# Performance work log

Hardware: AMD Instinct MI355X
Metric: run time of the kernel (lower is better)

## Reference

```python
"""Hybrid bidirectional encoder layer with parallel head groups (2-D neighbourhood attention heads + bidirectional order-2 Hyena long-convolution channel groups), post-LayerNorm with DeepNorm residual scaling, and a gated ConvFFN channel mixer. The same weights are applied to two request batches.

Inputs:  x_prompt (BATCH, SEQ, D_MODEL), x_sample (DEC_BATCH, DEC_SEQ, D_MODEL), per-layer weights stacked on a leading DEPTH axis.
Outputs: (y_prompt (BATCH, SEQ, D_MODEL), y_sample (DEC_BATCH, DEC_SEQ, D_MODEL)).
"""
import math
import jax, jax.numpy as jnp
from jax import lax
import numpy as np

D_MODEL = 1024
BATCH = 16
SEQ = 2048
DEPTH = 1
DEC_BATCH = 4
DEC_SEQ = 4096

GRID_W = 64
MIX_WIDTH = D_MODEL
ATTN_WIDTH = D_MODEL // 2
HYENA_WIDTH = MIX_WIDTH - ATTN_WIDTH
HEAD_DIM = 64
N_ATTN_HEADS = ATTN_WIDTH // HEAD_DIM
NA_ROWS_MAX = 8
NA_COLS = 16
HYENA_ORDER = 2
N_FILTERS = HYENA_ORDER - 1
FILTER_EMB = 33
FILTER_HIDDEN = 64
FILTER_INNER = 2
DECAY_TARGET = 1e-2
FAST_DECAY_PCT = 0.3
SLOW_DECAY_PCT = 1.5
MAX_DECAY = math.log(DECAY_TARGET) / FAST_DECAY_PCT
MIN_DECAY = math.log(DECAY_TARGET) / SLOW_DECAY_PCT
SHORT_CONV = 3
D_FF = 2816
FFN_CONV = 3
ALPHA = (2 * DEPTH) ** 0.25
BETA = (8 * DEPTH) ** -0.25
LN_EPS = 1e-5
RMS_EPS = 1e-6


def _layer_norm(x, g, b):
    x32 = x.astype(jnp.float32)
    mu = jnp.mean(x32, -1, keepdims=True)
    var = jnp.mean(jnp.square(x32 - mu), -1, keepdims=True)
    y = (x32 - mu) * lax.rsqrt(var + LN_EPS)
    return (y * g.astype(jnp.float32) + b.astype(jnp.float32)).astype(x.dtype)


def _rms_norm(x, g):
    x32 = x.astype(jnp.float32)
    y = x32 * lax.rsqrt(jnp.mean(jnp.square(x32), -1, keepdims=True) + RMS_EPS)
    return (y * g.astype(jnp.float32)).astype(x.dtype)


def _dwconv3(u, w, b):
    up = jnp.pad(u, ((0, 0), (1, 1), (0, 0)))
    return up[:, :-2] * w[0] + up[:, 1:-1] * w[1] + up[:, 2:] * w[2] + b


def _neighbourhood_attention(q, k, v, rpb):
    bsz, seq_len, _ = q.shape
    rows = seq_len // GRID_W
    kr = min(NA_ROWS_MAX, rows)
    shp = (bsz, rows, GRID_W, N_ATTN_HEADS, HEAD_DIM)
    q = q.reshape(shp) * (HEAD_DIM ** -0.5)
    k = k.reshape(shp)
    v = v.reshape(shp)
    r = np.arange(rows)
    row_idx = np.clip(r - kr // 2, 0, rows - kr)[:, None] + np.arange(kr)[None, :]
    c = np.arange(GRID_W)
    col_start = np.clip(c - NA_COLS // 2, 0, GRID_W - NA_COLS)
    col_mask = (c[None, :] >= col_start[:, None]) & (c[None, :] < col_start[:, None] + NA_COLS)
    dr = (row_idx - r[:, None]) + (NA_ROWS_MAX - 1)
    dc = np.clip(c[None, :] - c[:, None], -(NA_COLS - 1), NA_COLS - 1) + (NA_COLS - 1)
    bias = rpb[:, dr[:, None, :, None], dc[None, :, None, :]]
    k_blk = jnp.take(k, row_idx, axis=1)
    v_blk = jnp.take(v, row_idx, axis=1)
    s = jnp.einsum("brqhd,brikhd->bhrqik", q, k_blk).astype(jnp.float32)
    s = jnp.where(col_mask[None, None, None, :, None, :], s + bias.astype(jnp.float32)[None], -jnp.inf)
    p = jax.nn.softmax(s.reshape(s.shape[:4] + (kr * GRID_W,)), axis=-1).reshape(s.shape)
    o = jnp.einsum("bhrqik,brikhd->brqhd", p.astype(v.dtype), v_blk)
    return o.reshape(bsz, seq_len, N_ATTN_HEADS * HEAD_DIM)


def _hyena_filter_spectrum(seq_len, w1, b1, freq, w_inner, b_inner, w3):
    f32 = jnp.float32
    w1, b1, freq, w_inner, b_inner, w3 = (a.astype(f32) for a in (w1, b1, freq, w_inner, b_inner, w3))
    t = jnp.linspace(0.0, 1.0, seq_len, dtype=f32)[:, None]
    bands = (FILTER_EMB - 1) // 2
    freqs = jnp.linspace(1e-4, bands - 1, bands, dtype=f32)
    ang = (2.0 * math.pi * jnp.arange(seq_len, dtype=f32) / seq_len)[:, None] * freqs[None, :]
    z = jnp.concatenate([t, jnp.cos(ang), -jnp.sin(ang)], axis=-1)
    h = jnp.sin(freq * (z @ w1 + b1))
    for i in range(FILTER_INNER):
        h = jnp.sin(freq * (h @ w_inner[i] + b_inner[i]))
    h = (h @ w3).reshape(seq_len, 2, N_FILTERS, HYENA_WIDTH)
    deltas = jnp.abs(jnp.linspace(MIN_DECAY, MAX_DECAY, HYENA_WIDTH, dtype=f32))
    decay = jnp.exp(-t * deltas[None, :])
    h = h * decay[:, None, None, :]
    h_fwd, h_bwd = h[:, 0], h[:, 1]
    kern = jnp.concatenate([h_fwd, jnp.zeros_like(h_fwd[:1]), h_bwd[:0:-1]], axis=0)
    return jnp.fft.rfft(kern, axis=0)


def _hyena_mixer(u3, short_w, short_b, w1, b1, freq, w_inner, b_inner, w3, fbias):
    seq_len = u3.shape[1]
    uc = _dwconv3(u3, short_w, short_b)
    gates = [uc[..., o * HYENA_WIDTH:(o + 1) * HYENA_WIDTH].astype(jnp.float32) for o in range(HYENA_ORDER)]
    z = uc[..., HYENA_ORDER * HYENA_WIDTH:].astype(jnp.float32)
    kf = _hyena_filter_spectrum(seq_len, w1, b1, freq, w_inner, b_inner, w3)
    fb = fbias.astype(jnp.float32)
    for o, gate in enumerate(reversed(gates[1:])):
        z = z * gate
        zf = jnp.fft.rfft(z, n=2 * seq_len, axis=1)
        z = jnp.fft.irfft(zf * kf[:, o][None], n=2 * seq_len, axis=1)[:, :seq_len] + z * fb[o]
    return (z * gates[0]).astype(u3.dtype)


def _encoder_layer(x, w_in, short_w, short_b, rpb, filt_w1, filt_b1, filt_freq, filt_w_inner,
                   filt_b_inner, filt_w3, filt_bias, g_attn, g_hyena, w_out, ln1_g, ln1_b,
                   ffn_w_in, ffn_conv_w, ffn_conv_b, ffn_w_out, ln2_g, ln2_b):
    proj = jnp.einsum("bld,de->ble", x, w_in)
    q = proj[..., :ATTN_WIDTH]
    k = proj[..., ATTN_WIDTH:2 * ATTN_WIDTH]
    v = proj[..., 2 * ATTN_WIDTH:3 * ATTN_WIDTH]
    attn = _neighbourhood_attention(q, k, v, rpb)
    hy = _hyena_mixer(proj[..., 3 * ATTN_WIDTH:], short_w, short_b, filt_w1, filt_b1, filt_freq,
                      filt_w_inner, filt_b_inner, filt_w3, filt_bias)
    merged = jnp.concatenate([_rms_norm(attn, g_attn), _rms_norm(hy, g_hyena)], axis=-1)
    x = _layer_norm(ALPHA * x + merged @ w_out, ln1_g, ln1_b)
    u = _dwconv3(x @ ffn_w_in, ffn_conv_w, ffn_conv_b)
    hid = u[..., :D_FF] * jax.nn.gelu(u[..., D_FF:], approximate=False)
    x = _layer_norm(ALPHA * x + hid @ ffn_w_out, ln2_g, ln2_b)
    return x


def _trunk(x, params):
    for layer in range(DEPTH):
        x = _encoder_layer(x, *[p[layer] for p in params])
    return x


def setup_inputs(seed: int = 0) -> dict:
    key = jax.random.key(seed)
    ks = jax.random.split(key, 26)
    f32 = jnp.float32

    def nrm(k, shape, scale):
        return jax.random.normal(k, shape, f32) * scale

    n_proj = 3 * ATTN_WIDTH + (HYENA_ORDER + 1) * HYENA_WIDTH
    n_hy = (HYENA_ORDER + 1) * HYENA_WIDTH
    return {
        "x_prompt": nrm(ks[0], (BATCH, SEQ, D_MODEL), 1.0),
        "x_sample": nrm(ks[1], (DEC_BATCH, DEC_SEQ, D_MODEL), 1.0),
        "w_in": nrm(ks[2], (DEPTH, D_MODEL, n_proj), D_MODEL ** -0.5),
        "short_w": nrm(ks[3], (DEPTH, SHORT_CONV, n_hy), SHORT_CONV ** -0.5),
        "short_b": nrm(ks[4], (DEPTH, n_hy), 0.02),
        "rpb": nrm(ks[5], (DEPTH, N_ATTN_HEADS, 2 * NA_ROWS_MAX - 1, 2 * NA_COLS - 1), 0.1),
        "filt_w1": nrm(ks[6], (DEPTH, FILTER_EMB, FILTER_HIDDEN), FILTER_EMB ** -0.5),
        "filt_b1": nrm(ks[7], (DEPTH, FILTER_HIDDEN), 0.1),
        "filt_freq": 1.0 + nrm(ks[8], (DEPTH, FILTER_HIDDEN), 0.05),
        "filt_w_inner": nrm(ks[9], (DEPTH, FILTER_INNER, FILTER_HIDDEN, FILTER_HIDDEN), FILTER_HIDDEN ** -0.5),
        "filt_b_inner": nrm(ks[10], (DEPTH, FILTER_INNER, FILTER_HIDDEN), 0.1),
        "filt_w3": nrm(ks[11], (DEPTH, FILTER_HIDDEN, 2 * N_FILTERS * HYENA_WIDTH), FILTER_HIDDEN ** -0.5),
        "filt_bias": nrm(ks[12], (DEPTH, N_FILTERS, HYENA_WIDTH), 1.0),
        "g_attn": 1.0 + nrm(ks[13], (DEPTH, ATTN_WIDTH), 0.02),
        "g_hyena": 1.0 + nrm(ks[14], (DEPTH, HYENA_WIDTH), 0.02),
        "w_out": nrm(ks[15], (DEPTH, MIX_WIDTH, D_MODEL), MIX_WIDTH ** -0.5 * BETA),
        "ln1_g": 1.0 + nrm(ks[16], (DEPTH, D_MODEL), 0.02),
        "ln1_b": nrm(ks[17], (DEPTH, D_MODEL), 0.02),
        "ffn_w_in": nrm(ks[18], (DEPTH, D_MODEL, 2 * D_FF), D_MODEL ** -0.5),
        "ffn_conv_w": nrm(ks[19], (DEPTH, FFN_CONV, 2 * D_FF), FFN_CONV ** -0.5),
        "ffn_conv_b": nrm(ks[20], (DEPTH, 2 * D_FF), 0.02),
        "ffn_w_out": nrm(ks[21], (DEPTH, D_FF, D_MODEL), D_FF ** -0.5 * BETA),
        "ln2_g": 1.0 + nrm(ks[22], (DEPTH, D_MODEL), 0.02),
        "ln2_b": nrm(ks[23], (DEPTH, D_MODEL), 0.02),
    }


def reference(x_prompt, x_sample, w_in, short_w, short_b, rpb, filt_w1, filt_b1, filt_freq,
              filt_w_inner, filt_b_inner, filt_w3, filt_bias, g_attn, g_hyena, w_out, ln1_g, ln1_b,
              ffn_w_in, ffn_conv_w, ffn_conv_b, ffn_w_out, ln2_g, ln2_b):
    params = (w_in, short_w, short_b, rpb, filt_w1, filt_b1, filt_freq, filt_w_inner, filt_b_inner,
              filt_w3, filt_bias, g_attn, g_hyena, w_out, ln1_g, ln1_b, ffn_w_in, ffn_conv_w,
              ffn_conv_b, ffn_w_out, ln2_g, ln2_b)
    y_prompt = _trunk(x_prompt, params)
    y_sample = _trunk(x_sample, params)
    return (y_prompt, y_sample)
```

## Files before the change

### kernel.hip

```cpp
#include <hip/hip_runtime.h>
#include <hip/hip_cooperative_groups.h>
#include <cstdio>
#include <cstdint>
namespace cg = cooperative_groups;
namespace pg8 {
#define PG8_LAS __attribute__((address_space(3)))
typedef unsigned short bf16_t;
typedef short bf16x8 __attribute__((ext_vector_type(8)));
typedef float f32x4 __attribute__((ext_vector_type(4)));
typedef unsigned u32x4 __attribute__((ext_vector_type(4)));
constexpr int BM = 256, BK = 64, HALF = 128, HTB = HALF * BK * 2  , STAGE_BYTES = 8 * HTB, NXCD = 8, WGM = 8;

__host__ __device__ __forceinline__ int lds_byte(int r, int c) { const int st = (r >> 4) * 2 + (c >> 5), rr = r & 15, cc = c & 31, ob = rr * 64 + cc * 2; return st * 1024 + (ob ^ (((ob >> 9) & 1) << 5)); }
__host__ __device__ __forceinline__ void stage_rc(int b, int& R, int& C) { const int st = b / 1024, sb = b % 1024, swz = sb ^ (((sb >> 9) & 1) << 5); R = (st >> 1) * 16 + swz / 64; C = (st & 1) * 32 + (swz % 64) / 2; }
__host__ __device__ __forceinline__ int perm32(int rho) { const int n = rho >> 4, i = rho & 15; return 8 * (i >> 2) + 4 * n + (i & 3); }

struct Unit { int pm, pn; };
struct Gemm { const bf16_t* A; const bf16_t* Bt; int M, N, K; };

struct StaticOrder {
    int nM, nN, nwg, G, c;
    __host__ __device__ void init(int M, int N, int G_, int c_) { nM = M / BM; nN = N / BM; nwg = nM * nN; G = G_; c = c_; }
    __host__ __device__ bool next(int i, Unit& u) const {
        const long L = (long)i * G + c; if (L >= nwg) return false;
// ... 329 lines not shown
      for (int f = 0; f < 64; ++f) a += H1[p_ * 65 + f] * wi[f * 64 + j_];
      H2[p_ * 65 + j_] = fast_sin(fqj * a); }
    __syncthreads();
    { float a = bi[64 + j_];
#pragma unroll 8
      for (int f = 0; f < 64; ++f) a += H2[p_ * 65 + f] * wi[4096 + f * 64 + j_];
      H1[p_ * 65 + j_] = fast_sin(fqj * a); }
    __syncthreads();
    const int c = tid;
    float af[NP], ab[NP];
#pragma unroll
    for (int p = 0; p < NP; ++p) { af[p] = 0.f; ab[p] = 0.f; }
#pragma unroll 4
    for (int k = 0; k < 64; ++k) { const float wf = w3[k * 1024 + c], wb = w3[k * 1024 + 512 + c];
#pragma unroll
        for (int p = 0; p < NP; ++p) { const float h = H1[p * 65 + k]; af[p] += h * wf; ab[p] += h * wb; } }
    const float MIN_DECAY = -3.0701134573253945f, MAX_DECAY = -15.350567286626973f;
    const float delta = fabsf(MIN_DECAY + (float)c * ((MAX_DECAY - MIN_DECAY) / 511.0f));
    bf16_t* c0 = Rg + (size_t)c * (4 * L); bf16_t* c1 = c0 + 2 * L;
#pragma unroll
    for (int p = 0; p < NP; ++p) { const int t = t0 + p; const float tl = (float)t / (float)(L - 1); const float dec = __expf(-tl * delta);
        const bf16_t hf = (bf16_t)(pk2(af[p] * dec, 0.f) & 0xffffu), hb = (bf16_t)(pk2(ab[p] * dec, 0.f) & 0xffffu);
        c0[L - t] = hf; c1[L - t - 1] = hf;
        if (t >= 1) { c0[L + t] = hb; c1[L + t - 1] = hb; } else { c0[0] = 0; c1[2 * L - 1] = 0; } }
    __syncthreads();
}

__device__ __forceinline__ void p0_prologue(const Args& A, LAS unsigned char* lds, int tid, int wave, int lane) {
    unsigned char* ws = A.ws;
    const int bx = blockIdx.x, G = gridDim.x;
    for (int u = bx; u < 768; u += G) { if (u < 256) filter_unit<L_P>(A, (bf16_t*)(ws + WS_FILT_P), lds, u, tid); else filter_unit<L_S>(A, (bf16_t*)(ws + WS_FILT_S), lds, u - 256, tid); }
    __syncthreads();
    LAS float* scr = (LAS float*)(lds + wave * 16384);
    const int gw = bx * 8 + wave, NGW = G * 8;
    constexpr int I1 = 16 * 96, I2 = 16 * 32, I3 = 16 * 176, I4 = 44 * 32;
    for (int it = gw; it < I1 + I2 + I3 + I4; it += NGW) {
        int r = it;
        if (r < I1) { p0_transpose_item(A.in[I_WIN], 1024, 3072, (bf16_t*)(ws + WS_WIN), scr, r, lane); continue; } r -= I1;
        if (r < I2) { p0_transpose_item(A.in[I_WOUT], 1024, 1024, (bf16_t*)(ws + WS_WOUT), scr, r, lane); continue; } r -= I2;
        if (r < I3) { p0_transpose_item(A.in[I_FFW1], 1024, 5632, (bf16_t*)(ws + WS_WF1), scr, r, lane); continue; } r -= I3;
        p0_transpose_item(A.in[I_FFW2], 2816, 1024, (bf16_t*)(ws + WS_WF2), scr, r, lane);
    }
    bf16_t* xb = (bf16_t*)(ws + WS_XB);
    for (int m = gw; m < T_TOK; m += NGW) {
        const float* xr = (m < TOK_P) ? (A.in[I_XP] + (size_t)m * DM) : (A.in[I_XS] + (size_t)(m - TOK_P) * DM);
        const f32x4* x4 = (const f32x4*)xr + lane; u32x2* o = (u32x2*)(xb + (size_t)m * DM) + lane;
#pragma unroll
        for (int j = 0; j < 4; ++j) { const f32x4 v = x4[64 * j]; u32x2 w; w.x = pk2(v.x, v.y); w.y = pk2(v.z, v.w); o[64 * j] = w; }
    }
}

__device__ __forceinline__ s16x4 tr_read(unsigned lds_addr) { s16x4 r; asm volatile("ds_read_b64_tr_b16 %0, %1\n\ts_waitcnt lgkmcnt(0)" : "=&v"(r) : "v"(lds_addr) : "memory"); return r; }

__device__ __forceinline__ void attn_pass(const bf16_t* proj, const LAS float* bl, LAS unsigned char* vl, int tok0, int seqbase, int r, int r0, int h, int qt, int lane, unsigned (&ob)[16], float& ssout) {
    const int rr = lane & 31, hh = lane >> 5;
    bf16x8 qf[4];
#pragma unroll
    for (int ks = 0; ks < 4; ++ks) qf[ks] = *(const bf16x8*)(proj + (size_t)(tok0 + 32 * qt + rr) * NPROJ + 64 * h + 16 * ks + 8 * hh);
    f32x16 o[2];
#pragma unroll
    for (int a = 0; a < 2; ++a)
#pragma unroll
        for (int i = 0; i < 16; ++i) o[a][i] = 0.f;
    float m_run = -1e30f, l_run = 0.f;
    const float LOG2E = 1.4426950408889634f;
    const unsigned vbase = (unsigned)(size_t)vl;
    const int i16 = lane & 15, tq = i16 >> 2, tp = i16 & 3, blk = (lane >> 4) & 1;
    const int qc = 32 * qt + rr, cs = min(max(qc - 8, 0), 48);
#pragma unroll 1
    for (int kr = 0; kr < 8; ++kr) {
        const int ktok0 = seqbase + 64 * (r0 + kr);
#pragma unroll
        for (int i = 0; i < 8; ++i) { const int key = (lane >> 3) + 8 * i; const u32x4 v = *(const u32x4*)(proj + (size_t)(ktok0 + key) * NPROJ + 1024 + 64 * h + 8 * (lane & 7));
            *(LAS u32x4*)(vl + key * 144 + 16 * (lane & 7)) = v; }
        f32x16 s[2];
#pragma unroll
        for (int a = 0; a < 2; ++a)
#pragma unroll
            for (int i = 0; i < 16; ++i) s[a][i] = 0.f;
#pragma unroll
        for (int kt = 0; kt < 2; ++kt)
#pragma unroll
            for (int ks = 0; ks < 4; ++ks) { const bf16x8 kf = *(const bf16x8*)(proj + (size_t)(ktok0 + 32 * kt + rr) * NPROJ + 512 + 64 * h + 16 * ks + 8 * hh);
                s[kt] = MFMA32(kf, qf[ks], s[kt]); }
        const int dr = r0 + kr - r + 7; const LAS float* brow = bl + dr * 31 + 15;
        float mx = -1e30f;
#pragma unroll
        for (int kt = 0; kt < 2; ++kt)
#pragma unroll
            for (int i = 0; i < 16; ++i) { const int kc = 32 * kt + crow(i, hh); const bool valid = (kc >= cs) && (kc < cs + 16);
                const int bi = min(max(kc - qc, -15), 15);
                const float v = valid ? (s[kt][i] * 0.125f + brow[bi]) * LOG2E : -INFINITY; s[kt][i] = v; mx = fmaxf(mx, v); }
        mx = fmaxf(mx, __shfl_xor(mx, 32));
        const float mnew = fmaxf(m_run, mx), alpha = __builtin_amdgcn_exp2f(m_run - mnew);
        float sum = 0.f;
#pragma unroll
        for (int kt = 0; kt < 2; ++kt)
#pragma unroll
            for (int i = 0; i < 16; ++i) { const float p = __builtin_amdgcn_exp2f(s[kt][i] - mnew); s[kt][i] = p; sum += p; }
        sum += __shfl_xor(sum, 32);
        l_run = l_run * alpha + sum; m_run = mnew;
#pragma unroll
        for (int dt = 0; dt < 2; ++dt)
#pragma unroll
            for (int i = 0; i < 16; ++i) o[dt][i] *= alpha;
        LDS_WAIT();
#pragma unroll
        for (int kt = 0; kt < 2; ++kt)
#pragma unroll
            for (int st = 0; st < 2; ++st) {
                u32x4 w;
                w.x = pk2(s[kt][8 * st + 0], s[kt][8 * st + 1]); w.y = pk2(s[kt][8 * st + 2], s[kt][8 * st + 3]);
                w.z = pk2(s[kt][8 * st + 4], s[kt][8 * st + 5]); w.w = pk2(s[kt][8 * st + 6], s[kt][8 * st + 7]);
                const bf16x8 pf = __builtin_bit_cast(bf16x8, w);
#pragma unroll
                for (int dt = 0; dt < 2; ++dt) {
                    const unsigned a0 = vbase + (unsigned)((32 * kt + 16 * st + 4 * hh + tq) * 144 + 64 * dt + 32 * blk + 8 * tp);
                    const s16x4 lo = tr_read(a0), hi = tr_read(a0 + 8 * 144);
                    const bf16x8 vf = __builtin_shufflevector(lo, hi, 0, 1, 2, 3, 4, 5, 6, 7);
                    o[dt] = MFMA32(vf, pf, o[dt]);
                }
            }
    }
    const float inv = 1.0f / l_run; float ss = 0.f;
#pragma unroll
    for (int dt = 0; dt < 2; ++dt)
#pragma unroll
        for (int g = 0; g < 4; ++g) { const float v0 = o[dt][4 * g] * inv, v1 = o[dt][4 * g + 1] * inv, v2 = o[dt][4 * g + 2] * inv, v3 = o[dt][4 * g + 3] * inv;
            ss += (v0 * v0 + v1 * v1) + (v2 * v2 + v3 * v3); ob[dt * 8 + 2 * g] = pk2(v0, v1); ob[dt * 8 + 2 * g + 1] = pk2(v2, v3); }
    ss += __shfl_xor(ss, 32);
    ssout = ss;
}

__device__ __forceinline__ void attn_unit(const bf16_t* proj, const float* rpb, const float* g_attn, bf16_t* merged, LAS unsigned char* lds, int u, int wave, int lane) {
    const int tok0 = 64 * u; int rows, r, seqbase;
    if (u < 512) { rows = 32; r = u & 31; seqbase = (u >> 5) * 2048; } else { const int v = u - 512; rows = 64; r = v & 63; seqbase = TOK_P + (v >> 6) * 4096; }
    const int r0 = min(max(r - 4, 0), rows - 8);
    const int h = wave, rr = lane & 31, hh = lane >> 5;
    LAS unsigned char* vl = lds + wave * 9216;
    LAS float* bl = (LAS float*)(lds + 73728 + wave * 1920);
    LAS float* ssq = (LAS float*)(lds + 73728 + 8 * 1920);
    for (int i = lane; i < 465; i += 64) bl[i] = rpb[h * 465 + i];
    LDS_WAIT();
    unsigned ob0[16], ob1[16]; float ss0, ss1;
    attn_pass(proj, bl, vl, tok0, seqbase, r, r0, h, 0, lane, ob0, ss0);
    attn_pass(proj, bl, vl, tok0, seqbase, r, r0, h, 1, lane, ob1, ss1);
    if (hh == 0) { ssq[wave * 64 + rr] = ss0; ssq[wave * 64 + 32 + rr] = ss1; }
    __syncthreads();
#pragma unroll
    for (int qt = 0; qt < 2; ++qt) { float tot = 0.f;
#pragma unroll
        for (int w = 0; w < 8; ++w) tot += ssq[w * 64 + 32 * qt + rr];
        const float rs = 1.0f / sqrtf(tot * (1.0f / 512.0f) + RMS_EPS_F);
#pragma unroll
        for (int dt = 0; dt < 2; ++dt)
#pragma unroll
            for (int g = 0; g < 4; ++g) { const int d = 32 * dt + 8 * g + 4 * hh; const f32x4 gv = *(const f32x4*)(g_attn + 64 * h + d);
                const unsigned p0 = qt ? ob1[dt * 8 + 2 * g] : ob0[dt * 8 + 2 * g], p1 = qt ? ob1[dt * 8 + 2 * g + 1] : ob0[dt * 8 + 2 * g + 1];
                u32x2 w; w.x = pk2(bflo(p0) * rs * gv.x, bfhi(p0) * rs * gv.y); w.y = pk2(bflo(p1) * rs * gv.z, bfhi(p1) * rs * gv.w);
                *(LAS u32x2*)(vl + (32 * qt + rr) * 144 + 2 * d) = w; } }
    LDS_WAIT();
#pragma unroll
    for (int i = 0; i < 8; ++i) { const int q = (lane >> 3) + 8 * i; const u32x4 v = *(const LAS u32x4*)(vl + q * 144 + 16 * (lane & 7));
        *(u32x4*)(merged + (size_t)(tok0 + q) * DM + 64 * h + 8 * (lane & 7)) = v; }
    __syncthreads();
}

__device__ __forceinline__ void hyprep_unit(const bf16_t* proj, const float* sw, const float* sb, bf16_t* vT, bf16_t* x0T, LAS unsigned char* lds, int u, int tid) {
    const int tok0 = 64 * u; int L, s_tile, seqbase;
    if (u < 512) { L = 2048; s_tile = (u & 31) * 64; seqbase = (u >> 5) * 2048; } else { const int v = u - 512; L = 4096; s_tile = (v & 63) * 64; seqbase = TOK_P + (v >> 6) * 4096; }
    LAS unsigned* VL = (LAS unsigned*)lds;
    LAS unsigned* XL = VL + 512 * 33;
    const int half = tid >> 8, cp = tid & 255, c = 2 * cp;
    float w[3][3][2], bb[3][2];
#pragma unroll
    for (int st = 0; st < 3; ++st) {
#pragma unroll
        for (int k = 0; k < 3; ++k) { const f32x2 t = *(const f32x2*)(sw + k * 1536 + st * 512 + c); w[st][k][0] = t.x; w[st][k][1] = t.y; }
        const f32x2 t = *(const f32x2*)(sb + st * 512 + c); bb[st][0] = t.x; bb[st][1] = t.y; }
    const int sbeg = s_tile + 32 * half;
    const bf16_t* pbase = proj + (size_t)(tok0 + 32 * half) * NPROJ + 1536 + c;
    float prev[3][2], cur[3][2], nxt[3][2];
#pragma unroll
    for (int st = 0; st < 3; ++st) {
        unsigned a = 0u; if (sbeg - 1 >= 0) a = *(const unsigned*)(pbase - NPROJ + st * 512);
        const unsigned b = *(const unsigned*)(pbase + st * 512);
        prev[st][0] = bflo(a); prev[st][1] = bfhi(a); cur[st][0] = bflo(b); cur[st][1] = bfhi(b); }
    float vprev[2] = {0.f, 0.f}, xprev[2] = {0.f, 0.f};
#pragma unroll 4
    for (int i = 0; i < 32; ++i) {
        float uc[3][2];
#pragma unroll
        for (int st = 0; st < 3; ++st) {
            unsigned a = 0u; if (sbeg + i + 1 < L) a = *(const unsigned*)(pbase + (size_t)(i + 1) * NPROJ + st * 512);
            nxt[st][0] = bflo(a); nxt[st][1] = bfhi(a);
#pragma unroll
            for (int e = 0; e < 2; ++e) { uc[st][e] = w[st][0][e] * prev[st][e] + w[st][1][e] * cur[st][e] + w[st][2][e] * nxt[st][e] + bb[st][e]; prev[st][e] = cur[st][e]; cur[st][e] = nxt[st][e]; }
        }
        const float v0 = uc[2][0] * uc[1][0], v1 = uc[2][1] * uc[1][1];
        if (i & 1) { const int tp = (32 * half + i) >> 1;
            VL[c * 33 + tp] = pk2(vprev[0], v0); VL[(c + 1) * 33 + tp] = pk2(vprev[1], v1);
            XL[c * 33 + tp] = pk2(xprev[0], uc[0][0]); XL[(c + 1) * 33 + tp] = pk2(xprev[1], uc[0][1]); }
        vprev[0] = v0; vprev[1] = v1; xprev[0] = uc[0][0]; xprev[1] = uc[0][1];
    }
    __syncthreads();
    const size_t obase = (size_t)512 * seqbase + s_tile;
    for (int it = tid; it < 2 * 512 * 8; it += 512) { const int arr = it >> 12, row = (it >> 3) & 511, ch = it & 7;
        const LAS unsigned* src = (arr ? XL : VL) + row * 33 + 4 * ch; u32x4 v; v.x = src[0]; v.y = src[1]; v.z = src[2]; v.w = src[3];
        *(u32x4*)((arr ? x0T : vT) + obase + (size_t)row * L + 8 * ch) = v; }
    __syncthreads();
}

template <int L, int B>
__device__ __forceinline__ void toeplitz_unit(const bf16_t* Rg, const bf16_t* vT, bf16_t* hyT, const bf16_t* x0T, const float* fbias, LAS unsigned char* lds, int c, size_t kind_base, int tid, int wave, int lane) {
    constexpr int NB = L / 64, T1PT = 32 / B, PAD = T1PT - 1, NTILES = NB / T1PT, NTW = NTILES / 8;
    constexpr int VROWS = (NB + 2 * PAD) * B, VBYTES = VROWS * 144;
    LAS unsigned char* Vl = lds;
    LAS unsigned* E = (LAS unsigned*)(lds + VBYTES);
    LAS unsigned* O = E + L + 16;
    const bf16_t* vch = vT + kind_base + (size_t)c * L;
    bf16_t* hch = hyT + kind_base + (size_t)c * L;
    const bf16_t* xch = x0T + kind_base + (size_t)c * L;
    for (int idx = tid; idx < NB * B * 8; idx += 512) { const int ch = idx & 7, row = idx >> 3, b = row % B, s1 = row / B;
        const u32x4 v = *(const u32x4*)(vch + (size_t)b * 512 * L + 64 * s1 + 8 * ch);
        *(LAS u32x4*)(Vl + ((s1 + PAD) * B + b) * 144 + 16 * ch) = v; }
    for (int idx = tid; idx < 2 * PAD * B * 9; idx += 512) { const int ch = idx % 9, row = idx / 9; const int rrow = row < PAD * B ? row : (NB * B + row);
        *(LAS u32x4*)(Vl + rrow * 144 + 16 * ch) = (u32x4){0u, 0u, 0u, 0u}; }
    { const u32x4* src = (const u32x4*)(Rg + (size_t)c * 4 * L);
      for (int idx = tid; idx < L / 2; idx += 512) { const int cp = idx / (L / 4), k = idx % (L / 4); const u32x4 v = src[idx]; *(LAS u32x4*)((cp ? O : E) + 4 * k) = v; } }
    __syncthreads();
    const int rr = lane & 31, hh = lane >> 5;
    const LAS unsigned* fb = ((rr & 1) ? O : E) + ((L + 8 * hh - rr - (rr & 1)) >> 1);
    f32x16 acc[NTW][2];
#pragma unroll
    for (int i = 0; i < NTW; ++i)
#pragma unroll
        for (int m = 0; m < 2; ++m)
#pragma unroll
            for (int k = 0; k < 16; ++k) acc[i][m][k] = 0.f;
    const int t1l = rr / B, bcol = rr % B;
    const int dlo = T1PT * wave - (NB - 1), dhi = T1PT * (wave + 8 * (NTW - 1)) + T1PT - 1;
    for (int d = dlo; d <= dhi; ++d) {
        bf16x8 F[6];
#pragma unroll
        for (int q = 0; q < 6; ++q) { const LAS unsigned* p = fb - 8 * (4 * d - 3 + q); u32x4 w; w.x = p[0]; w.y = p[1]; w.z = p[2]; w.w = p[3]; F[q] = __builtin_bit_cast(bf16x8, w); }
#pragma unroll
        for (int i = 0; i < NTW; ++i) { const int j = wave + 8 * i;
            if (d >= T1PT * j - (NB - 1) && d <= T1PT * j + T1PT - 1) {
                const LAS unsigned char* vb = Vl + ((T1PT * j + t1l - d + PAD) * B + bcol) * 144 + 16 * hh;
#pragma unroll
                for (int kt = 0; kt < 4; ++kt) { const bf16x8 bf = *(const LAS bf16x8*)(vb + 32 * kt);
#pragma unroll
                    for (int mt = 0; mt < 2; ++mt) acc[i][mt] = MFMA32(F[2 * mt - kt + 3], bf, acc[i][mt]); }
            } }
    }
    const float fbv = fbias[c];
// ... 82 lines not shown
            na = (f32x4){bflo(a.x), bfhi(a.x), bflo(a.y), bfhi(a.y)}; ng = (f32x4){bflo(b.x), bfhi(b.x), bflo(b.y), bfhi(b.y)};
            const f32x4 va = wa[0] * pa + wa[1] * ca + wa[2] * na + ba, vg = wg[0] * pg + wg[1] * cg_ + wg[2] * ng + bg;
            const pg8::f32x2 g01 = pg8::gelu_pk((pg8::f32x2){vg[0], vg[1]}), g23 = pg8::gelu_pk((pg8::f32x2){vg[2], vg[3]});
            const f32x4 hv = va * (f32x4){g01.x, g01.y, g23.x, g23.y};
            u32x2 w; w.x = pk2(hv[0], hv[1]); w.y = pk2(hv[2], hv[3]);
            *(u32x2*)(H + (size_t)(t0 + i) * DFF + c) = w;
            pa = ca; pg = cg_; ca = na; cg_ = ng;
        }
    }
}

constexpr int NPHASE = 15;
__global__ void __launch_bounds__(512) fwd_kernel(Args A) {
    extern __shared__ __attribute__((aligned(16))) unsigned char lds_raw[];
    LAS unsigned char* lds = (LAS unsigned char*)lds_raw;
    cg::grid_group grid = cg::this_grid();
    const int tid = threadIdx.x, lane = tid & 63, wave = __builtin_amdgcn_readfirstlane(tid >> 6);
    const int bx = blockIdx.x, G = gridDim.x;
    unsigned char* ws = A.ws;
    bf16_t* xb = (bf16_t*)(ws + WS_XB); bf16_t* merged = xb;
    bf16_t* proj = (bf16_t*)(ws + WS_PROJ);
    bf16_t* vT = (bf16_t*)A.out; bf16_t* x0T = vT + (size_t)T_TOK * HYW; bf16_t* hyT = x0T + (size_t)T_TOK * HYW;
    bf16_t* x1b = (bf16_t*)(ws + WS_X1B); bf16_t* ubuf = (bf16_t*)(ws + WS_U); bf16_t* hbuf = (bf16_t*)(ws + WS_HID);
    const int lo = A.ph_lo, hi = A.ph_hi;
    volatile LAS unsigned* bst = (volatile LAS unsigned*)(lds + LDS_BYTES - 64);
    if (tid < 16) bst[tid] = 0u;
    __syncthreads();
    XcdBarrier xbar = xcd_barrier_post((unsigned*)ws + A.li * XCD_BAR_WORDS, bst);
#ifndef PHASE_MASK
#define PHASE_MASK 0x7fff
#endif
#define IN(k) (((PHASE_MASK >> (k)) & 1) && lo <= (k) && (k) < hi)
#ifndef DUP_PHASE
#define DUP_PHASE -1
#endif
#define REPS(k)
#ifndef CG_SEAMS
#define CG_SEAMS 1
#endif
#define SEAM(k) do { if (IN(k) && IN((k) + 1)) { if ((k) < CG_SEAMS) grid.sync(); else xcd_barrier(xbar); } } while (0)
#ifdef EXTRA_SYNCS
    for (int i_ = 0; i_ < EXTRA_SYNCS; ++i_) grid.sync();
#endif
    if (IN(0)) REPS(0) { p0_prologue(A, lds, tid, wave, lane); }
    SEAM(0);
    if (IN(1)) REPS(1) { pg8::Gemm g{xb, (const bf16_t*)(ws + WS_WIN), T_TOK, NPROJ, DM}; pg8::StaticOrder S; S.init(T_TOK, NPROJ, G, bx);
        pg8::EpiBf16<0> E{proj, NPROJ, nullptr, 0, 0, 1.f};
        pg8::gemm_phase<pg8::EpiBf16<0>, pg8::StaticOrder, true, true>(lds, g, S, E); }
    SEAM(1);
    if (IN(2)) {
#ifndef ATT_REPS
#define ATT_REPS 1
#endif
        for (int rep_ = 0; rep_ < ATT_REPS; ++rep_) for (int u = bx; u < 768; u += G) attn_unit(proj, A.in[I_RPB], A.in[I_GA], merged, lds, u, wave, lane);
        REPS(20) for (int u = bx; u < 768; u += G) hyprep_unit(proj, A.in[I_SW], A.in[I_SB], vT, x0T, lds, u, tid);
    }
    SEAM(2);
    if (IN(3)) {
        REPS(3) for (int u = bx; u < 1024; u += G) {
            if (u < 512) toeplitz_unit<L_P, 16>((const bf16_t*)(ws + WS_FILT_P), vT, hyT, x0T, A.in[I_FBIAS], lds, u, 0, tid, wave, lane);
            else toeplitz_unit<L_S, 4>((const bf16_t*)(ws + WS_FILT_S), vT, hyT, x0T, A.in[I_FBIAS], lds, u - 512, (size_t)512 * TOK_P, tid, wave, lane);
        }
    }
    SEAM(3);
    if (IN(4)) REPS(4) { for (int u = bx; u < 768; u += G) hynorm_unit(hyT, A.in[I_GH], merged, lds, u, tid, wave, lane); }
    SEAM(4);
    if (IN(5)) REPS(5) {
        { pg8::Gemm g{merged, (const bf16_t*)(ws + WS_WOUT), TOK_P, DM, DM}; pg8::StaticOrder S; S.init(TOK_P, DM, G, bx);
          pg8::EpiAxpyF32 E{A.in[I_XP], A.out, DM, ALPHA_F};
          pg8::gemm_phase<pg8::EpiAxpyF32, pg8::StaticOrder, true, true>(lds, g, S, E); }
        { pg8::Gemm g{merged + (size_t)TOK_P * DM, (const bf16_t*)(ws + WS_WOUT), T_TOK - TOK_P, DM, DM}; pg8::StaticOrder S; S.init(T_TOK - TOK_P, DM, G, bx);
          pg8::EpiAxpyF32 E{A.in[I_XS], A.out + (size_t)TOK_P * DM, DM, ALPHA_F};
          pg8::gemm_phase<pg8::EpiAxpyF32, pg8::StaticOrder, true, true>(lds, g, S, E); }
    }
    SEAM(5);
    if (IN(6)) ln_rows(A.out, x1b, A.in[I_LN1G], A.in[I_LN1B], bx * 8 + wave, G * 8, lane);
    SEAM(6);
#pragma unroll
    for (int k = 0; k < NCHUNK + 1; ++k) {
        const int ph = 7 + 2 * k;
        if (IN(ph)) {
            if (k >= 1) { pg8::Gemm g{hbuf, (const bf16_t*)(ws + WS_WF2), CHUNK, DM, DFF}; pg8::StaticOrder S; S.init(CHUNK, DM, G, bx);
                float* o = A.out + (size_t)(k - 1) * CHUNK * DM; pg8::EpiAxpyF32 E{o, o, DM, ALPHA_F};
                pg8::gemm_phase<pg8::EpiAxpyF32, pg8::StaticOrder, true, true>(lds, g, S, E); }
            if (k < NCHUNK) REPS(7 + 100 * k) { pg8::Gemm g{x1b + (size_t)k * CHUNK * DM, (const bf16_t*)(ws + WS_WF1), CHUNK, NFF, DM}; pg8::StaticOrder S; S.init(CHUNK, NFF, G, bx);
                pg8::EpiBf16<0> E{ubuf, NFF, nullptr, 0, 0, 1.f};
                pg8::gemm_phase<pg8::EpiBf16<0>, pg8::StaticOrder, true, true>(lds, g, S, E); }
        }
        SEAM(ph);
        if (k < NCHUNK) {
            if (IN(ph + 1)) REPS(8 + 100 * k) convgelu_chunk(ubuf, hbuf, A.in[I_FFCW], A.in[I_FFCB], k < 2 ? L_P : L_S, bx * 512 + tid, G * 512);
            SEAM(ph + 1);
        }
    }
    if (IN(14)) ln_rows(A.out, nullptr, A.in[I_LN2G], A.in[I_LN2B], bx * 8 + wave, G * 8, lane);
#undef IN
#undef SEAM
}

#ifndef MK_PER_PHASE
#define MK_PER_PHASE 0
#endif
extern "C" void kernel_launch(void* const* d_in, const int* in_sizes, int n_in, void* d_out, int out_size, void* d_ws, size_t ws_size, hipStream_t stream) {
    static int grid = 0;
    if (grid == 0) {
        if (n_in != 24 || out_size != T_TOK * DM || ws_size < WS_NEED) { fprintf(stderr, "kernel_launch: unexpected shapes n_in %d out %d ws %zu\n", n_in, out_size, ws_size); grid = -1; return; }
        int dev = 0, cus = 0, per_cu = 0;
// ... 28 lines not shown
```

Before: 2.609 ms.

## Restructure neighbourhood attention pass and vectorize Hyena short-conv prep

The attention pass becomes templated on the query tile. It prefetches the next key row's K and V into registers while the current row computes, and it skips MFMA steps and exp work for key columns that fall outside the 16-wide column window. It also applies a lazy online-softmax rescale, only when the running max grows by more than 8, and folds log2e into the relative-position bias stored in LDS. Output normalisation now goes through LDS with a single pass, the Hyena short-conv prep is vectorized to four channels per thread, and attention units are assigned to blocks XCD-aware when G is 256. These aim to cut global-memory latency, wasted MFMA and exp work, and register pressure, at the cost of more registers and LDS and some added complexity.

```diff
diff --git a/kernel.hip b/kernel.hip
--- a/kernel.hip
+++ b/kernel.hip
@@ -405,27 +405,51 @@
 
 __device__ __forceinline__ s16x4 tr_read(unsigned lds_addr) { s16x4 r; asm volatile("ds_read_b64_tr_b16 %0, %1\n\ts_waitcnt lgkmcnt(0)" : "=&v"(r) : "v"(lds_addr) : "memory"); return r; }
 
-__device__ __forceinline__ void attn_pass(const bf16_t* proj, const LAS float* bl, LAS unsigned char* vl, int tok0, int seqbase, int r, int r0, int h, int qt, int lane, unsigned (&ob)[16], float& ssout) {
+__device__ constexpr bool att_need(int QT, int kt, int i) { return QT == 0 ? (kt == 0 || i < 4) : (kt == 1 || i >= 12); }
+template <int KT, int ST>
+__device__ __forceinline__ void att_pv_step(const f32x16 (&s)[2], f32x16 (&o)[2], unsigned abase) {
+    u32x4 w;
+    w.x = pk2(s[KT][8 * ST + 0], s[KT][8 * ST + 1]); w.y = pk2(s[KT][8 * ST + 2], s[KT][8 * ST + 3]);
+    w.z = pk2(s[KT][8 * ST + 4], s[KT][8 * ST + 5]); w.w = pk2(s[KT][8 * ST + 6], s[KT][8 * ST + 7]);
+    const bf16x8 pf = __builtin_bit_cast(bf16x8, w);
+    s16x4 l0, h0, l1, h1;
+    constexpr int OFF = (32 * KT + 16 * ST) * 144;
+    asm volatile("ds_read_b64_tr_b16 %0, %4 offset:%5\n\tds_read_b64_tr_b16 %1, %4 offset:%6\n\tds_read_b64_tr_b16 %2, %4 offset:%7\n\tds_read_b64_tr_b16 %3, %4 offset:%8\n\ts_waitcnt lgkmcnt(0)"
+                 : "=&v"(l0), "=&v"(h0), "=&v"(l1), "=&v"(h1) : "v"(abase), "i"(OFF), "i"(OFF + 8 * 144), "i"(OFF + 64), "i"(OFF + 64 + 8 * 144) : "memory");
+    const bf16x8 v0 = __builtin_shufflevector(l0, h0, 0, 1, 2, 3, 4, 5, 6, 7), v1 = __builtin_shufflevector(l1, h1, 0, 1, 2, 3, 4, 5, 6, 7);
+    o[0] = MFMA32(v0, pf, o[0]); o[1] = MFMA32(v1, pf, o[1]);
+}
+template <int QT>
+__device__ __forceinline__ void attn_pass(const bf16_t* proj, const LAS float* bl, LAS unsigned char* vl, int tok0, int seqbase, int r, int r0, int h, int lane, LAS unsigned char* odst, float& ssout) {
     const int rr = lane & 31, hh = lane >> 5;
     bf16x8 qf[4];
 #pragma unroll
-    for (int ks = 0; ks < 4; ++ks) qf[ks] = *(const bf16x8*)(proj + (size_t)(tok0 + 32 * qt + rr) * NPROJ + 64 * h + 16 * ks + 8 * hh);
+    for (int ks = 0; ks < 4; ++ks) qf[ks] = *(const bf16x8*)(proj + (size_t)(tok0 + 32 * QT + rr) * NPROJ + 64 * h + 16 * ks + 8 * hh);
     f32x16 o[2];
 #pragma unroll
     for (int a = 0; a < 2; ++a)
 #pragma unroll
         for (int i = 0; i < 16; ++i) o[a][i] = 0.f;
-    float m_run = -1e30f, l_run = 0.f;
-    const float LOG2E = 1.4426950408889634f;
-    const unsigned vbase = (unsigned)(size_t)vl;
+    float m_run = 0.f, lsum = 0.f;
     const int i16 = lane & 15, tq = i16 >> 2, tp = i16 & 3, blk = (lane >> 4) & 1;
-    const int qc = 32 * qt + rr, cs = min(max(qc - 8, 0), 48);
+    const unsigned abase = (unsigned)(size_t)vl + (unsigned)((4 * hh + tq) * 144 + 32 * blk + 8 * tp);
+    const int qc = 32 * QT + rr, cs = min(max(qc - 8, 0), 48), xm = 4 * hh - cs;
+    const LAS float* blane = bl + 64 + 15 + 4 * hh - qc;
+    const bf16_t* kbase = proj + (size_t)(seqbase + 64 * r0 + rr) * NPROJ + 512 + 64 * h + 8 * hh;
+    const bf16_t* vgbase = proj + (size_t)(seqbase + 64 * r0 + (lane >> 3)) * NPROJ + 1024 + 64 * h + 8 * (lane & 7);
+    LAS unsigned char* vst = vl + (lane >> 3) * 144 + 16 * (lane & 7);
+    bf16x8 Kc[2][4]; u32x4 Vr[8];
+#pragma unroll
+    for (int kt = 0; kt < 2; ++kt)
+#pragma unroll
+        for (int ks = 0; ks < 4; ++ks) Kc[kt][ks] = *(const bf16x8*)(kbase + (size_t)(32 * kt) * NPROJ + 16 * ks);
+#pragma unroll
+    for (int i = 0; i < 8; ++i) Vr[i] = *(const u32x4*)(vgbase + (size_t)(8 * i) * NPROJ);
+#pragma unroll
+    for (int i = 0; i < 8; ++i) *(LAS u32x4*)(vst + 8 * i * 144) = Vr[i];
+    LDS_WAIT();
 #pragma unroll 1
     for (int kr = 0; kr < 8; ++kr) {
-        const int ktok0 = seqbase + 64 * (r0 + kr);
-#pragma unroll
-        for (int i = 0; i < 8; ++i) { const int key = (lane >> 3) + 8 * i; const u32x4 v = *(const u32x4*)(proj + (size_t)(ktok0 + key) * NPROJ + 1024 + 64 * h + 8 * (lane & 7));
-            *(LAS u32x4*)(vl + key * 144 + 16 * (lane & 7)) = v; }
         f32x16 s[2];
 #pragma unroll
         for (int a = 0; a < 2; ++a)
@@ -434,53 +458,53 @@
 #pragma unroll
         for (int kt = 0; kt < 2; ++kt)
 #pragma unroll
-            for (int ks = 0; ks < 4; ++ks) { const bf16x8 kf = *(const bf16x8*)(proj + (size_t)(ktok0 + 32 * kt + rr) * NPROJ + 512 + 64 * h + 16 * ks + 8 * hh);
-                s[kt] = MFMA32(kf, qf[ks], s[kt]); }
-        const int dr = r0 + kr - r + 7; const LAS float* brow = bl + dr * 31 + 15;
+            for (int ks = 0; ks < 4; ++ks) s[kt] = MFMA32(Kc[kt][ks], qf[ks], s[kt]);
+        if (kr < 7) {
+            const size_t adv = (size_t)(64 * (kr + 1)) * NPROJ;
+#pragma unroll
+            for (int kt = 0; kt < 2; ++kt)
+#pragma unroll
+                for (int ks = 0; ks < 4; ++ks) Kc[kt][ks] = *(const bf16x8*)(kbase + adv + (size_t)(32 * kt) * NPROJ + 16 * ks);
+#pragma unroll
+            for (int i = 0; i < 8; ++i) Vr[i] = *(const u32x4*)(vgbase + adv + (size_t)(8 * i) * NPROJ);
+        }
+        const int dr = r0 + kr - r + 7; const LAS float* brow = blane + dr * 31;
+        const float C1 = 0.125f * 1.4426950408889634f;
         float mx = -1e30f;
 #pragma unroll
         for (int kt = 0; kt < 2; ++kt)
 #pragma unroll
-            for (int i = 0; i < 16; ++i) { const int kc = 32 * kt + crow(i, hh); const bool valid = (kc >= cs) && (kc < cs + 16);
-                const int bi = min(max(kc - qc, -15), 15);
-                const float v = valid ? (s[kt][i] * 0.125f + brow[bi]) * LOG2E : -INFINITY; s[kt][i] = v; mx = fmaxf(mx, v); }
+            for (int i = 0; i < 16; ++i) if (att_need(QT, kt, i)) { const int ce = 32 * kt + (i & 3) + 8 * (i >> 2);
+                const bool valid = (unsigned)(xm + ce) < 16u;
+                const float bval = brow[ce]; const float sv = s[kt][i] * C1 + bval;
+                const float v = valid ? sv : -INFINITY; s[kt][i] = v; mx = fmaxf(mx, v); }
         mx = fmaxf(mx, __shfl_xor(mx, 32));
-        const float mnew = fmaxf(m_run, mx), alpha = __builtin_amdgcn_exp2f(m_run - mnew);
-        float sum = 0.f;
+        if (kr == 0) m_run = mx;
+        else if (__any(mx > m_run + 8.0f)) { const float mnew = fmaxf(m_run, mx), alpha = __builtin_amdgcn_exp2f(m_run - mnew); lsum *= alpha; m_run = mnew;
+#pragma unroll
+            for (int dt = 0; dt < 2; ++dt)
+#pragma unroll
+                for (int i = 0; i < 16; ++i) o[dt][i] *= alpha; }
 #pragma unroll
         for (int kt = 0; kt < 2; ++kt)
 #pragma unroll
-            for (int i = 0; i < 16; ++i) { const float p = __builtin_amdgcn_exp2f(s[kt][i] - mnew); s[kt][i] = p; sum += p; }
-        sum += __shfl_xor(sum, 32);
-        l_run = l_run * alpha + sum; m_run = mnew;
-#pragma unroll
-        for (int dt = 0; dt < 2; ++dt)
-#pragma unroll
-            for (int i = 0; i < 16; ++i) o[dt][i] *= alpha;
-        LDS_WAIT();
-#pragma unroll
-        for (int kt = 0; kt < 2; ++kt)
-#pragma unroll
-            for (int st = 0; st < 2; ++st) {
-                u32x4 w;
-                w.x = pk2(s[kt][8 * st + 0], s[kt][8 * st + 1]); w.y = pk2(s[kt][8 * st + 2], s[kt][8 * st + 3]);
-                w.z = pk2(s[kt][8 * st + 4], s[kt][8 * st + 5]); w.w = pk2(s[kt][8 * st + 6], s[kt][8 * st + 7]);
-                const bf16x8 pf = __builtin_bit_cast(bf16x8, w);
-#pragma unroll
-                for (int dt = 0; dt < 2; ++dt) {
-                    const unsigned a0 = vbase + (unsigned)((32 * kt + 16 * st + 4 * hh + tq) * 144 + 64 * dt + 32 * blk + 8 * tp);
-                    const s16x4 lo = tr_read(a0), hi = tr_read(a0 + 8 * 144);
-                    const bf16x8 vf = __builtin_shufflevector(lo, hi, 0, 1, 2, 3, 4, 5, 6, 7);
-                    o[dt] = MFMA32(vf, pf, o[dt]);
-                }
-            }
-    }
+            for (int i = 0; i < 16; ++i) { if (att_need(QT, kt, i)) { const float p = __builtin_amdgcn_exp2f(s[kt][i] - m_run); s[kt][i] = p; lsum += p; } else s[kt][i] = 0.f; }
+        if (QT == 0) { att_pv_step<0, 0>(s, o, abase); att_pv_step<0, 1>(s, o, abase); att_pv_step<1, 0>(s, o, abase); }
+        else { att_pv_step<0, 1>(s, o, abase); att_pv_step<1, 0>(s, o, abase); att_pv_step<1, 1>(s, o, abase); }
+        if (kr < 7) {
+#pragma unroll
+            for (int i = 0; i < 8; ++i) *(LAS u32x4*)(vst + 8 * i * 144) = Vr[i];
+            LDS_WAIT();
+        }
+    }
+    const float l_run = lsum + __shfl_xor(lsum, 32);
     const float inv = 1.0f / l_run; float ss = 0.f;
 #pragma unroll
     for (int dt = 0; dt < 2; ++dt)
 #pragma unroll
         for (int g = 0; g < 4; ++g) { const float v0 = o[dt][4 * g] * inv, v1 = o[dt][4 * g + 1] * inv, v2 = o[dt][4 * g + 2] * inv, v3 = o[dt][4 * g + 3] * inv;
-            ss += (v0 * v0 + v1 * v1) + (v2 * v2 + v3 * v3); ob[dt * 8 + 2 * g] = pk2(v0, v1); ob[dt * 8 + 2 * g + 1] = pk2(v2, v3); }
+            ss += (v0 * v0 + v1 * v1) + (v2 * v2 + v3 * v3); u32x2 w; w.x = pk2(v0, v1); w.y = pk2(v2, v3);
+            *(LAS u32x2*)(odst + rr * 144 + 2 * (32 * dt + 8 * g + 4 * hh)) = w; }
     ss += __shfl_xor(ss, 32);
     ssout = ss;
 }
@@ -491,31 +515,28 @@
     const int r0 = min(max(r - 4, 0), rows - 8);
     const int h = wave, rr = lane & 31, hh = lane >> 5;
     LAS unsigned char* vl = lds + wave * 9216;
-    LAS float* bl = (LAS float*)(lds + 73728 + wave * 1920);
-    LAS float* ssq = (LAS float*)(lds + 73728 + 8 * 1920);
-    for (int i = lane; i < 465; i += 64) bl[i] = rpb[h * 465 + i];
+    LAS float* bl = (LAS float*)(lds + 73728 + wave * 2432);
+    LAS float* ssq = (LAS float*)(lds + 73728 + 8 * 2432);
+    for (int i = lane; i < 608; i += 64) { const int j = i - 64; bl[i] = (j >= 0 && j < 465) ? rpb[h * 465 + j] * 1.4426950408889634f : 0.f; }
     LDS_WAIT();
-    unsigned ob0[16], ob1[16]; float ss0, ss1;
-    attn_pass(proj, bl, vl, tok0, seqbase, r, r0, h, 0, lane, ob0, ss0);
-    attn_pass(proj, bl, vl, tok0, seqbase, r, r0, h, 1, lane, ob1, ss1);
+    LAS unsigned char* ost0 = lds + 95232 + wave * 4608;
+    float ss0, ss1;
+    attn_pass<0>(proj, bl, vl, tok0, seqbase, r, r0, h, lane, ost0, ss0);
+    attn_pass<1>(proj, bl, vl, tok0, seqbase, r, r0, h, lane, vl + 32 * 144, ss1);
     if (hh == 0) { ssq[wave * 64 + rr] = ss0; ssq[wave * 64 + 32 + rr] = ss1; }
     __syncthreads();
-#pragma unroll
-    for (int qt = 0; qt < 2; ++qt) { float tot = 0.f;
-#pragma unroll
-        for (int w = 0; w < 8; ++w) tot += ssq[w * 64 + 32 * qt + rr];
-        const float rs = 1.0f / sqrtf(tot * (1.0f / 512.0f) + RMS_EPS_F);
-#pragma unroll
-        for (int dt = 0; dt < 2; ++dt)
-#pragma unroll
-            for (int g = 0; g < 4; ++g) { const int d = 32 * dt + 8 * g + 4 * hh; const f32x4 gv = *(const f32x4*)(g_attn + 64 * h + d);
-                const unsigned p0 = qt ? ob1[dt * 8 + 2 * g] : ob0[dt * 8 + 2 * g], p1 = qt ? ob1[dt * 8 + 2 * g + 1] : ob0[dt * 8 + 2 * g + 1];
-                u32x2 w; w.x = pk2(bflo(p0) * rs * gv.x, bfhi(p0) * rs * gv.y); w.y = pk2(bflo(p1) * rs * gv.z, bfhi(p1) * rs * gv.w);
-                *(LAS u32x2*)(vl + (32 * qt + rr) * 144 + 2 * d) = w; } }
-    LDS_WAIT();
-#pragma unroll
-    for (int i = 0; i < 8; ++i) { const int q = (lane >> 3) + 8 * i; const u32x4 v = *(const LAS u32x4*)(vl + q * 144 + 16 * (lane & 7));
-        *(u32x4*)(merged + (size_t)(tok0 + q) * DM + 64 * h + 8 * (lane & 7)) = v; }
+    float tot = 0.f;
+#pragma unroll
+    for (int w = 0; w < 8; ++w) tot += ssq[w * 64 + lane];
+    const float rs = 1.0f / sqrtf(tot * (1.0f / 512.0f) + RMS_EPS_F);
+    const f32x4 g0 = *(const f32x4*)(g_attn + 64 * h + 8 * (lane & 7)), g1 = *(const f32x4*)(g_attn + 64 * h + 8 * (lane & 7) + 4);
+#pragma unroll
+    for (int i = 0; i < 8; ++i) { const int q = (lane >> 3) + 8 * i; const float rq = __shfl(rs, q);
+        const LAS unsigned char* src = (i < 4 ? ost0 + q * 144 : vl + q * 144) + 16 * (lane & 7);
+        const u32x4 v = *(const LAS u32x4*)src; u32x4 w;
+        w.x = pk2(bflo(v.x) * rq * g0.x, bfhi(v.x) * rq * g0.y); w.y = pk2(bflo(v.y) * rq * g0.z, bfhi(v.y) * rq * g0.w);
+        w.z = pk2(bflo(v.z) * rq * g1.x, bfhi(v.z) * rq * g1.y); w.w = pk2(bflo(v.w) * rq * g1.z, bfhi(v.w) * rq * g1.w);
+        *(u32x4*)(merged + (size_t)(tok0 + q) * DM + 64 * h + 8 * (lane & 7)) = w; }
     __syncthreads();
 }
 
@@ -524,37 +545,39 @@
     if (u < 512) { L = 2048; s_tile = (u & 31) * 64; seqbase = (u >> 5) * 2048; } else { const int v = u - 512; L = 4096; s_tile = (v & 63) * 64; seqbase = TOK_P + (v >> 6) * 4096; }
     LAS unsigned* VL = (LAS unsigned*)lds;
     LAS unsigned* XL = VL + 512 * 33;
-    const int half = tid >> 8, cp = tid & 255, c = 2 * cp;
-    float w[3][3][2], bb[3][2];
+    const int tslot = tid >> 7, cgp = tid & 127, c = 4 * cgp;
+    f32x4 w[3][3], bb[3];
 #pragma unroll
     for (int st = 0; st < 3; ++st) {
 #pragma unroll
-        for (int k = 0; k < 3; ++k) { const f32x2 t = *(const f32x2*)(sw + k * 1536 + st * 512 + c); w[st][k][0] = t.x; w[st][k][1] = t.y; }
-        const f32x2 t = *(const f32x2*)(sb + st * 512 + c); bb[st][0] = t.x; bb[st][1] = t.y; }
-    const int sbeg = s_tile + 32 * half;
-    const bf16_t* pbase = proj + (size_t)(tok0 + 32 * half) * NPROJ + 1536 + c;
-    float prev[3][2], cur[3][2], nxt[3][2];
-#pragma unroll
-    for (int st = 0; st < 3; ++st) {
-        unsigned a = 0u; if (sbeg - 1 >= 0) a = *(const unsigned*)(pbase - NPROJ + st * 512);
-        const unsigned b = *(const unsigned*)(pbase + st * 512);
-        prev[st][0] = bflo(a); prev[st][1] = bfhi(a); cur[st][0] = bflo(b); cur[st][1] = bfhi(b); }
-    float vprev[2] = {0.f, 0.f}, xprev[2] = {0.f, 0.f};
-#pragma unroll 4
-    for (int i = 0; i < 32; ++i) {
-        float uc[3][2];
-#pragma unroll
-        for (int st = 0; st < 3; ++st) {
-            unsigned a = 0u; if (sbeg + i + 1 < L) a = *(const unsigned*)(pbase + (size_t)(i + 1) * NPROJ + st * 512);
-            nxt[st][0] = bflo(a); nxt[st][1] = bfhi(a);
-#pragma unroll
-            for (int e = 0; e < 2; ++e) { uc[st][e] = w[st][0][e] * prev[st][e] + w[st][1][e] * cur[st][e] + w[st][2][e] * nxt[st][e] + bb[st][e]; prev[st][e] = cur[st][e]; cur[st][e] = nxt[st][e]; }
+        for (int k = 0; k < 3; ++k) w[st][k] = *(const f32x4*)(sw + k * 1536 + st * 512 + c);
+        bb[st] = *(const f32x4*)(sb + st * 512 + c); }
+#pragma unroll 1
+    for (int half = 0; half < 2; ++half) {
+        const int tb = 16 * tslot + 8 * half;
+        const int sbeg = s_tile + tb;
+        const bf16_t* pbase = proj + (size_t)(tok0 + tb) * NPROJ + 1536 + c;
+        u32x2 raw[10][3];
+#pragma unroll
+        for (int rI = 0; rI < 10; ++rI) { const int sp = sbeg + rI - 1; const bool ok = (sp >= 0) && (sp < L);
+#pragma unroll
+            for (int st = 0; st < 3; ++st) { u32x2 t = {0u, 0u}; if (ok) t = *(const u32x2*)(pbase + (ptrdiff_t)(rI - 1) * NPROJ + st * 512); raw[rI][st] = t; } }
+        f32x4 vprev, xprev;
+#pragma unroll
+        for (int i = 0; i < 8; ++i) {
+            f32x4 uc[3];
+#pragma unroll
+            for (int st = 0; st < 3; ++st) {
+                const f32x4 p0 = {bflo(raw[i][st].x), bfhi(raw[i][st].x), bflo(raw[i][st].y), bfhi(raw[i][st].y)};
+                const f32x4 p1 = {bflo(raw[i + 1][st].x), bfhi(raw[i + 1][st].x), bflo(raw[i + 1][st].y), bfhi(raw[i + 1][st].y)};
+                const f32x4 p2 = {bflo(raw[i + 2][st].x), bfhi(raw[i + 2][st].x), bflo(raw[i + 2][st].y), bfhi(raw[i + 2][st].y)};
+                uc[st] = w[st][0] * p0 + w[st][1] * p1 + w[st][2] * p2 + bb[st]; }
+            const f32x4 vv = uc[2] * uc[1];
+            if (i & 1) { const int tp = (tb + i) >> 1;
+#pragma unroll
+                for (int e = 0; e < 4; ++e) { VL[(c + e) * 33 + tp] = pk2(vprev[e], vv[e]); XL[(c + e) * 33 + tp] = pk2(xprev[e], uc[0][e]); } }
+            vprev = vv; xprev = uc[0];
         }
-        const float v0 = uc[2][0] * uc[1][0], v1 = uc[2][1] * uc[1][1];
-        if (i & 1) { const int tp = (32 * half + i) >> 1;
-            VL[c * 33 + tp] = pk2(vprev[0], v0); VL[(c + 1) * 33 + tp] = pk2(vprev[1], v1);
-            XL[c * 33 + tp] = pk2(xprev[0], uc[0][0]); XL[(c + 1) * 33 + tp] = pk2(xprev[1], uc[0][1]); }
-        vprev[0] = v0; vprev[1] = v1; xprev[0] = uc[0][0]; xprev[1] = uc[0][1];
     }
     __syncthreads();
     const size_t obase = (size_t)512 * seqbase + s_tile;
@@ -743,7 +766,8 @@
 #ifndef ATT_REPS
 #define ATT_REPS 1
 #endif
-        for (int rep_ = 0; rep_ < ATT_REPS; ++rep_) for (int u = bx; u < 768; u += G) attn_unit(proj, A.in[I_RPB], A.in[I_GA], merged, lds, u, wave, lane);
+        for (int rep_ = 0; rep_ < ATT_REPS; ++rep_) { if (G == 256) { for (int i = 0; i < 3; ++i) attn_unit(proj, A.in[I_RPB], A.in[I_GA], merged, lds, 96 * (bx & 7) + (bx >> 3) + 32 * i, wave, lane); }
+            else { for (int u = bx; u < 768; u += G) attn_unit(proj, A.in[I_RPB], A.in[I_GA], merged, lds, u, wave, lane); } }
         REPS(20) for (int u = bx; u < 768; u += G) hyprep_unit(proj, A.in[I_SW], A.in[I_SB], vT, x0T, lds, u, tid);
     }
     SEAM(2);
```

Result: faster. 2.418 ms (-7.3%).
